# Kernel tuning notes

Measured on AMD Instinct MI355X. Metric: run time of the kernel, lower is better.

Reference implementation:

```python
"""Hybrid diffusion / flow-matching backbone: 4 interleaved post-norm (DeepNorm) layers over latent tokens with an un-noised context prefix.

Inputs:  x (BATCH, SEQ, D_MODEL) noisy latent tokens (flattened grid, row = t // GRID_W, col = t % GRID_W)
         c (BATCH, D_MODEL) per-sample conditioning vector
         ctx (BATCH, CTX_LEN, D_MODEL) context tokens, c_ctx (D_MODEL,) learned context modulation vector
         plus all per-layer parameters.
Output:  latent stream (BATCH, SEQ, D_MODEL).
Layer i uses token mixer (i mod 2): 0 = chunked gMLP spatial-gating unit, 1 = bidirectional multi-scale retention
(chunkwise recurrent form); every layer is followed by a squared-ReLU MLP. Each sub-layer: h = x*(1+scale)+shift,
x <- LayerNorm(alpha*x + gate*f(h)).
"""
import jax
import jax.numpy as jnp
from jax import lax

D_MODEL = 1024
BATCH = 32
SEQ = 2048
DEPTH = 4

GRID_W = 64
CTX_LEN = 256
N_MIXERS = 2
CHUNK_A = 128
D_A = 2 * D_MODEL
GROUPS_A = 8
RET_HEADS = 4
RET_DK = D_MODEL // RET_HEADS
RET_DV = 2 * RET_DK
RET_CHUNK = 128
QK_W = RET_HEADS * RET_DK
V_W = RET_HEADS * RET_DV
B_IN_W = 2 * QK_W + 3 * V_W
ROPE_BASE = 10000.0
D_FF = 4 * D_MODEL
LN_EPS = 1e-5
DN_ALPHA = (2 * DEPTH) ** 0.25
DN_BETA = (8 * DEPTH) ** -0.25
N_A_LAYERS = (DEPTH + 1) // 2
N_B_LAYERS = DEPTH // 2


def _layernorm(x, g, b):
    x32 = x.astype(jnp.float32)
    mu = jnp.mean(x32, -1, keepdims=True)
    var = jnp.mean(jnp.square(x32 - mu), -1, keepdims=True)
    return ((x32 - mu) * lax.rsqrt(var + LN_EPS)).astype(x.dtype) * g + b


def _headnorm(y):
    mu = jnp.mean(y, -1, keepdims=True)
    var = jnp.mean(jnp.square(y - mu), -1, keepdims=True)
    return (y - mu) * lax.rsqrt(var + LN_EPS)


def _sq_relu_mlp(h, w1, w2):
    return jnp.square(jax.nn.relu(h @ w1)) @ w2


def _chunk_gmlp(h, w_in, b_in, ln_g, ln_b, w_s, b_s, w_out):
    bn, L, _ = h.shape
    z = jax.nn.gelu(h @ w_in + b_in, approximate=False)
    u, v = z[..., :D_A], z[..., D_A:]
    v = _layernorm(v, ln_g, ln_b)
    v = v.reshape(bn, L // CHUNK_A, CHUNK_A, GROUPS_A, D_A // GROUPS_A)
    s = jnp.einsum('gij,bnjgc->bnigc', w_s, v) + b_s.T[:, :, None]
    return (u * s.reshape(bn, L, D_A)) @ w_out


def _rope_2d_tables(L, dtype):
    t = jnp.arange(L)
    row = (t // GRID_W).astype(jnp.float32)
    col = (t % GRID_W).astype(jnp.float32)
    n_freq = RET_DK // 4
    inv = ROPE_BASE ** (-jnp.arange(n_freq, dtype=jnp.float32) / n_freq)
    ang = jnp.concatenate([row[:, None] * inv, col[:, None] * inv], -1)
    return jnp.cos(ang).astype(dtype), jnp.sin(ang).astype(dtype)


def _rope(t, cos, sin):
    half = t.shape[-1] // 2
    t1, t2 = t[..., :half], t[..., half:]
    cs, sn = cos[None, :, None, :], sin[None, :, None, :]
    return jnp.concatenate([t1 * cs - t2 * sn, t1 * sn + t2 * cs], -1)


def _retention_scan(q, k, v, log_gamma, s0):
    '''Chunkwise-recurrent retention in one direction.
    q, k: (B, L, H, Dk); v: (B, L, H, Dv); log_gamma: (H,) float32; s0: (B, H, Dk, Dv) float32.
    Returns outputs (B, L, H, Dv) float32 and final state (B, H, Dk, Dv).'''
    bn, L, H, _ = q.shape
    dv = v.shape[-1]
    C = RET_CHUNK
    n = L // C
    pos = jnp.arange(C, dtype=jnp.float32)
    diff = pos[:, None] - pos[None, :]
    decay_in = jnp.where(diff[None] >= 0, jnp.exp(log_gamma[:, None, None] * jnp.maximum(diff, 0.0)[None]), 0.0)
    xi = jnp.exp(log_gamma[None, :] * (pos[:, None] + 1.0))
    zeta = jnp.exp(log_gamma[None, :] * (C - 1.0 - pos[:, None]))
    gamma_c = jnp.exp(log_gamma * C)

    def to_chunks(t):
        return t.astype(jnp.float32).reshape(bn, n, C, H, t.shape[-1]).swapaxes(0, 1)

    def step(S, qkv):
        qc, kc, vc = qkv
        scores = jnp.einsum('bihd,bjhd->bhij', qc, kc) * decay_in[None]
        intra = jnp.einsum('bhij,bjhe->bihe', scores, vc)
        inter = jnp.einsum('bihd,bhde->bihe', qc, S) * xi[None, :, :, None]
        S = S * gamma_c[None, :, None, None] + jnp.einsum('bjhd,bjhe->bhde', kc * zeta[None, :, :, None], vc)
        return S, intra + inter

    S, out = lax.scan(step, s0, (to_chunks(q), to_chunks(k), to_chunks(v)))
    return out.swapaxes(0, 1).reshape(bn, L, H, dv), S


def _retention_out(o_f, o_b, g_f, g_b, w_out):
    y = _headnorm(o_f) * jax.nn.silu(g_f.astype(jnp.float32)) + _headnorm(o_b) * jax.nn.silu(g_b.astype(jnp.float32))
    bn, L = y.shape[:2]
    return y.reshape(bn, L, V_W).astype(w_out.dtype) @ w_out


def _split_heads(p, bn, L):
    q = p[..., :QK_W].reshape(bn, L, RET_HEADS, RET_DK)
    k = p[..., QK_W:2 * QK_W].reshape(bn, L, RET_HEADS, RET_DK) * (RET_DK ** -0.5)
    v = p[..., 2 * QK_W:2 * QK_W + V_W].reshape(bn, L, RET_HEADS, RET_DV)
    return q, k, v


def _gates(p, bn, L):
    o = 2 * QK_W + V_W
    g_f = p[..., o:o + V_W].reshape(bn, L, RET_HEADS, RET_DV)
    g_b = p[..., o + V_W:o + 2 * V_W].reshape(bn, L, RET_HEADS, RET_DV)
    return g_f, g_b


def _retention_mixer(h_l, h_c, w_in, decay_p, w_out, need_ctx_out):
    bn, L, _ = h_l.shape
    lc = h_c.shape[1]
    log_gamma = jnp.log1p(-jnp.exp(decay_p.astype(jnp.float32)))
    flip = lambda t: jnp.flip(t, 1)

    p_c = h_c @ (w_in if need_ctx_out else w_in[:, :2 * QK_W + V_W])
    q_c, k_c, v_c = _split_heads(p_c, bn, lc)
    s0 = jnp.zeros((bn, RET_HEADS, RET_DK, RET_DV), jnp.float32)
    of_c, s_f = _retention_scan(q_c, k_c, v_c, log_gamma[0], s0)
    ob_c, s_b = _retention_scan(flip(q_c), flip(k_c), flip(v_c), log_gamma[1], s0)

    p_l = h_l @ w_in
    q_l, k_l, v_l = _split_heads(p_l, bn, L)
    cos, sin = _rope_2d_tables(L, q_l.dtype)
    q_l, k_l = _rope(q_l, cos, sin), _rope(k_l, cos, sin)
    of_l, _ = _retention_scan(q_l, k_l, v_l, log_gamma[0], s_f)
    ob_l, _ = _retention_scan(flip(q_l), flip(k_l), flip(v_l), log_gamma[1], s_b)
    gf_l, gb_l = _gates(p_l, bn, L)
    y_l = _retention_out(of_l, flip(ob_l), gf_l, gb_l, w_out)
    if need_ctx_out:
        gf_c, gb_c = _gates(p_c, bn, lc)
        y_c = _retention_out(of_c, flip(ob_c), gf_c, gb_c, w_out)
    else:
        y_c = None
    return y_l, y_c


def setup_inputs(seed: int = 0) -> dict:
    key = jax.random.key(seed)
    ks = jax.random.split(key, 26)
    f32 = jnp.float32

    def nrm(k, shape, scale=1.0):
        return jax.random.normal(k, shape, f32) * scale

    h_idx = jnp.arange(RET_HEADS, dtype=f32)
    decay_base = -(5.0 + h_idx) * jnp.log(2.0)
    return {
        'x': nrm(ks[0], (BATCH, SEQ, D_MODEL)),
        'c': nrm(ks[1], (BATCH, D_MODEL)),
        'ctx': nrm(ks[2], (BATCH, CTX_LEN, D_MODEL)),
        'c_ctx': nrm(ks[3], (D_MODEL,)),
        'ada_w': nrm(ks[4], (DEPTH, D_MODEL, 6 * D_MODEL), D_MODEL ** -0.5),
        'ada_b': nrm(ks[5], (DEPTH, 6 * D_MODEL), 0.02),
        'ln1_g': 1.0 + nrm(ks[6], (DEPTH, D_MODEL), 0.02),
        'ln1_b': nrm(ks[7], (DEPTH, D_MODEL), 0.02),
        'ln2_g': 1.0 + nrm(ks[8], (DEPTH, D_MODEL), 0.02),
        'ln2_b': nrm(ks[9], (DEPTH, D_MODEL), 0.02),
        'ffn_w1': nrm(ks[10], (DEPTH, D_MODEL, D_FF), D_MODEL ** -0.5),
        'ffn_w2': nrm(ks[11], (DEPTH, D_FF, D_MODEL), D_FF ** -0.5 * DN_BETA),
        'a_w_in': nrm(ks[12], (N_A_LAYERS, D_MODEL, 2 * D_A), D_MODEL ** -0.5),
        'a_b_in': nrm(ks[13], (N_A_LAYERS, 2 * D_A), 0.02),
        'a_ln_g': 1.0 + nrm(ks[14], (N_A_LAYERS, D_A), 0.02),
        'a_ln_b': nrm(ks[15], (N_A_LAYERS, D_A), 0.02),
        'a_w_s': nrm(ks[16], (N_A_LAYERS, GROUPS_A, CHUNK_A, CHUNK_A), CHUNK_A ** -0.5),
        'a_b_s': 1.0 + nrm(ks[17], (N_A_LAYERS, GROUPS_A, CHUNK_A), 0.02),
        'a_w_out': nrm(ks[18], (N_A_LAYERS, D_A, D_MODEL), D_A ** -0.5 * DN_BETA),
        'b_w_in': nrm(ks[19], (N_B_LAYERS, D_MODEL, B_IN_W), D_MODEL ** -0.5),
        'b_decay': jnp.broadcast_to(decay_base, (N_B_LAYERS, 2, RET_HEADS)) + nrm(ks[20], (N_B_LAYERS, 2, RET_HEADS), 0.05),
        'b_w_out': nrm(ks[21], (N_B_LAYERS, V_W, D_MODEL), V_W ** -0.5 * DN_BETA),
    }


def reference(x, c, ctx, c_ctx, ada_w, ada_b, ln1_g, ln1_b, ln2_g, ln2_b, ffn_w1, ffn_w2,
              a_w_in, a_b_in, a_ln_g, a_ln_b, a_w_s, a_b_s, a_w_out, b_w_in, b_decay, b_w_out):
    sc = jax.nn.silu(c)
    scc = jax.nn.silu(c_ctx)
    for i in range(DEPTH):
        need_ctx_out = i < DEPTH - 1
        mod_l = sc @ ada_w[i] + ada_b[i]
        sh1, s1, g1, sh2, s2, g2 = jnp.split(mod_l[:, None, :], 6, axis=-1)
        mod_c = scc @ ada_w[i] + ada_b[i]
        sh1c, s1c, g1c, sh2c, s2c, g2c = jnp.split(mod_c, 6, axis=-1)
        j = i // N_MIXERS
        h_l = x * (1.0 + s1) + sh1
        if i % N_MIXERS == 0:
            y_l = _chunk_gmlp(h_l, a_w_in[j], a_b_in[j], a_ln_g[j], a_ln_b[j], a_w_s[j], a_b_s[j], a_w_out[j])
            if need_ctx_out:
                y_c = _chunk_gmlp(ctx * (1.0 + s1c) + sh1c, a_w_in[j], a_b_in[j], a_ln_g[j], a_ln_b[j],
                                  a_w_s[j], a_b_s[j], a_w_out[j])
        else:
            y_l, y_c = _retention_mixer(h_l, ctx * (1.0 + s1c) + sh1c, b_w_in[j], b_decay[j], b_w_out[j],
                                        need_ctx_out)
        x = _layernorm(DN_ALPHA * x + g1 * y_l, ln1_g[i], ln1_b[i])
        x = _layernorm(DN_ALPHA * x + g2 * _sq_relu_mlp(x * (1.0 + s2) + sh2, ffn_w1[i], ffn_w2[i]),
                       ln2_g[i], ln2_b[i])
        if need_ctx_out:
            ctx = _layernorm(DN_ALPHA * ctx + g1c * y_c, ln1_g[i], ln1_b[i])
            ctx = _layernorm(DN_ALPHA * ctx + g2c * _sq_relu_mlp(ctx * (1.0 + s2c) + sh2c, ffn_w1[i], ffn_w2[i]),
                             ln2_g[i], ln2_b[i])
    return x
```

## Files before the change

### kernel.hip

```cpp
#include <hip/hip_runtime.h>
#include <hip/hip_cooperative_groups.h>
#include <cstdio>
#include <cstdint>
#include <cstddef>
namespace pg8 {
#define PG8_LAS __attribute__((address_space(3)))
typedef unsigned short bf16_t;
typedef short bf16x8 __attribute__((ext_vector_type(8)));
typedef float f32x4 __attribute__((ext_vector_type(4)));
typedef unsigned u32x4 __attribute__((ext_vector_type(4)));
constexpr int BM = 256, BK = 64, HALF = 128, HTB = HALF * BK * 2  , STAGE_BYTES = 8 * HTB, NXCD = 8, WGM = 8;

__host__ __device__ __forceinline__ int lds_byte(int r, int c) { const int st = (r >> 4) * 2 + (c >> 5), rr = r & 15, cc = c & 31, ob = rr * 64 + cc * 2; return st * 1024 + (ob ^ (((ob >> 9) & 1) << 5)); }
__host__ __device__ __forceinline__ void stage_rc(int b, int& R, int& C) { const int st = b / 1024, sb = b % 1024, swz = sb ^ (((sb >> 9) & 1) << 5); R = (st >> 1) * 16 + swz / 64; C = (st & 1) * 32 + (swz % 64) / 2; }
__host__ __device__ __forceinline__ int perm32(int rho) { const int n = rho >> 4, i = rho & 15; return 8 * (i >> 2) + 4 * n + (i & 3); }

struct Unit { int pm, pn; };
struct Gemm { const bf16_t* A; const bf16_t* Bt; int K, lda, ldb; };


__device__ __forceinline__ unsigned cvt_pk_bf16(float lo, float hi) { unsigned r; asm volatile("v_cvt_pk_bf16_f32 %0, %1, %2" : "=v"(r) : "v"(lo), "v"(hi)); return r; }
typedef float f32x2 __attribute__((ext_vector_type(2)));
__device__ __forceinline__ f32x2 gelu_pk(f32x2 v) {
    const f32x2 av = __builtin_elementwise_abs(v), d = av * 0.2316418882f + 1.0f;
// ... 104 lines not shown
#pragma unroll
            for (int b = 0; b < 2; ++b)
#pragma unroll
                for (int m = 0; m < 4; ++m)
#pragma unroll
                    for (int n = 0; n < 2; ++n) acc[a][b][m][n] = (f32x4){0.f, 0.f, 0.f, 0.f};
        cur = nxt; cA = nA; cB = nB; ++ui;
        if constexpr (ALIGN_EPI) { if (wr == 1) PG8_BAR; }
    }
    PG8_WAIT_V(0);
    if constexpr (!ALIGN_EPI) { if (wr == 0) PG8_BAR; }
    PG8_BAR;
    if constexpr (Epi::AFTER_DRAIN) { E.fused(acc, cur, wr, wc, fr, fq, lds, wid, lane); S.done(cur); }
#undef PG8_SA
#undef PG8_SB
#undef PG8_STAGE
#undef PG8_LDA
#undef PG8_LDB
#undef PG8_MMA
#undef PG8_WAIT_V
#undef PG8_WAIT_L
#undef PG8_BAR
#undef PG8_SCHED
}
}

namespace cg = cooperative_groups;
using pg8::bf16_t; using pg8::bf16x8; using pg8::f32x4; using pg8::u32x4; using pg8::f32x2; using pg8::Unit; using pg8::cvt_pk_bf16;
#define LAS __attribute__((address_space(3)))
typedef short s16x4 __attribute__((ext_vector_type(4)));
typedef unsigned u32x2 __attribute__((ext_vector_type(2)));

constexpr int DM = 1024, NB = 32, RPB = 2304, MT = NB * RPB;
constexpr int HROWS = MT / 2;
constexpr int NTHR = 512, LDS_BYTES = 147456;
constexpr float LN_EPS = 1e-5f;
constexpr float DN_ALPHA = 1.6817928305074290f;

constexpr size_t SZ_W4 = (size_t)4096 * 1024 * 2;
constexpr size_t WS_MOD = 4096;
constexpr size_t WS_ROPE = WS_MOD + (size_t)4 * 33 * 6144 * 4;
constexpr size_t WS_CX = WS_ROPE + (size_t)2 * 2048 * 128 * 4;
constexpr size_t WS_WA_IN = WS_CX + (size_t)32 * 256 * 1024 * 4;
constexpr size_t WS_WA_OUT = WS_WA_IN + 2 * SZ_W4;
constexpr size_t WS_WB_QKV = WS_WA_OUT + SZ_W4;
constexpr size_t WS_WB_GATE = WS_WB_QKV + 2 * SZ_W4;
constexpr size_t WS_WB_OUT = WS_WB_GATE + 2 * SZ_W4;
constexpr size_t WS_W1 = WS_WB_OUT + SZ_W4;
constexpr size_t WS_W2 = WS_W1 + 4 * SZ_W4;
constexpr size_t WS_WS = WS_W2 + 4 * SZ_W4;
constexpr size_t WS_H = WS_WS + (size_t)2 * 8 * 128 * 128 * 2;
constexpr size_t WS_Z = WS_H + (size_t)MT * 1024 * 2;
constexpr size_t WS_ST = WS_Z + (size_t)MT * 4096 * 2;
constexpr size_t WS_END = WS_ST + (size_t)HROWS * 128 * 4;

struct Params {
    const float *x, *c, *ctx, *c_ctx, *ada_w, *ada_b, *ln1_g, *ln1_b, *ln2_g, *ln2_b, *ffn_w1, *ffn_w2, *a_w_in, *a_b_in, *a_ln_g, *a_ln_b, *a_w_s, *a_b_s, *a_w_out, *b_w_in, *b_decay, *b_w_out;
    float* out; unsigned char* ws;
};
typedef const unsigned long long __attribute__((address_space(4)))* KP64;
__device__ __forceinline__ Params kparams() {
    Params r;
#if defined(__HIP_DEVICE_COMPILE__)
    KP64 kp = (KP64)__builtin_amdgcn_kernarg_segment_ptr(); asm volatile("" : "+s"(kp));
    unsigned long long* d = (unsigned long long*)&r;
#pragma unroll
    for (int i = 0; i < (int)(sizeof(Params) / 8); ++i) d[i] = kp[i];
#endif
    return r;
}

__device__ __forceinline__ float bflo(unsigned w) { return __uint_as_float(w << 16); }
__device__ __forceinline__ float bfhi(unsigned w) { return __uint_as_float(w & 0xffff0000u); }
__device__ __forceinline__ float silu_f(float x) { return x / (1.f + __expf(-x)); }
__device__ __forceinline__ float wave_sum(float v) {
#pragma unroll
    for (int o = 32; o >= 1; o >>= 1) v += __shfl_xor(v, o);
    return v;
}
__device__ __forceinline__ f32x4 mfma16(bf16x8 a, bf16x8 b, f32x4 c) { return __builtin_amdgcn_mfma_f32_16x16x32_bf16(a, b, c, 0, 0, 0); }
__device__ __forceinline__ bf16x8 frag_tr(const LAS unsigned char* T, int ld, int k0, int x0, int lane) {
    const int fq = lane >> 4, li = lane & 15, q = li >> 2, p = li & 3;
    const LAS unsigned char* a = T + (k0 + 8 * fq + q) * ld + (x0 + 4 * p) * 2;
    const s16x4 lo = __builtin_amdgcn_ds_read_tr16_b64_v4i16((LAS s16x4*)a);
    const s16x4 hi = __builtin_amdgcn_ds_read_tr16_b64_v4i16((LAS s16x4*)(a + 4 * ld));
    bf16x8 r; r[0] = lo[0]; r[1] = lo[1]; r[2] = lo[2]; r[3] = lo[3]; r[4] = hi[0]; r[5] = hi[1]; r[6] = hi[2]; r[7] = hi[3];
    return r;
}
__device__ __forceinline__ bf16x8 frag_row(const LAS unsigned char* T, int ld, int x0, int k0, int lane) {
    return *(const LAS bf16x8*)(T + (x0 + (lane & 15)) * ld + (k0 + 8 * (lane >> 4)) * 2);
}
__device__ __forceinline__ u32x2 pack4(f32x4 v) { u32x2 w; w.x = cvt_pk_bf16(v[0], v[1]); w.y = cvt_pk_bf16(v[2], v[3]); return w; }

struct Sched {
    int nM, nN, nwg, G, c, pm_off, skip;
    __device__ void init(int nM_, int nN_, int G_, int c_, int pm_off_, int skip_) { nM = nM_; nN = nN_; nwg = nM * nN; G = G_; c = c_; pm_off = pm_off_; skip = skip_; }
    __device__ bool next(int i, Unit& u) const {
        const long L = (long)i * G + c; if (L >= nwg) return false;
        int wgid = (int)L; { const int q = nwg / pg8::NXCD, r = nwg % pg8::NXCD, xcd = wgid % pg8::NXCD, off = wgid / pg8::NXCD; wgid = (xcd < r ? xcd * (q + 1) : r * (q + 1) + (xcd - r) * q) + off; }
        const int nig = pg8::WGM * nN, gid = wgid / nig, fm = gid * pg8::WGM, gsz = (nM - fm) < pg8::WGM ? (nM - fm) : pg8::WGM;
        int pm = fm + ((wgid % nig) % gsz); u.pn = (wgid % nig) / gsz;
        if (skip) pm = (pm >> 3) * 9 + 1 + (pm & 7);
        u.pm = pm + pm_off; return true;
    }
    __device__ __forceinline__ void a_ready(const Unit&) const {}
    __device__ __forceinline__ void done(const Unit&) const {}
};

template <int ACT> struct EpiAct {
    static constexpr bool PERM = true, AFTER_DRAIN = false;
    bf16_t* O; int ldc; const float* bias;
    __device__ __forceinline__ void operator()(const f32x4 (&acc)[2][2][4][2], const Unit& u, int wr, int wc, int fr, int fq) const {
        const int row0 = u.pm * 256 + wr * 64 + fr, col0 = u.pn * 256 + wc * 32 + 8 * fq;
        f32x4 bv[2][2];
#pragma unroll
        for (int bj = 0; bj < 2; ++bj)
#pragma unroll
            for (int n = 0; n < 2; ++n) bv[bj][n] = (ACT == 1) ? *(const f32x4*)(bias + col0 + bj * 128 + 4 * n) : (f32x4){0.f, 0.f, 0.f, 0.f};
#pragma unroll
        for (int ai = 0; ai < 2; ++ai)
#pragma unroll
            for (int m = 0; m < 4; ++m) { bf16_t* rowp = O + (size_t)(row0 + ai * 128 + m * 16) * ldc + col0;
#pragma unroll
                for (int bj = 0; bj < 2; ++bj) { f32x4 v0 = acc[ai][bj][m][0], v1 = acc[ai][bj][m][1];
                    if (ACT == 1) { v0 = v0 + bv[bj][0]; v1 = v1 + bv[bj][1];
                        f32x2 a = pg8::gelu_pk((f32x2){v0[0], v0[1]}), b = pg8::gelu_pk((f32x2){v0[2], v0[3]}), c = pg8::gelu_pk((f32x2){v1[0], v1[1]}), d = pg8::gelu_pk((f32x2){v1[2], v1[3]});
                        v0 = (f32x4){a.x, a.y, b.x, b.y}; v1 = (f32x4){c.x, c.y, d.x, d.y}; }
                    if (ACT == 2) {
#pragma unroll
                        for (int j = 0; j < 4; ++j) { const float p0 = fmaxf(v0[j], 0.f), p1 = fmaxf(v1[j], 0.f); v0[j] = p0 * p0; v1[j] = p1 * p1; } }
                    u32x4 w; w.x = cvt_pk_bf16(v0[0], v0[1]); w.y = cvt_pk_bf16(v0[2], v0[3]); w.z = cvt_pk_bf16(v1[0], v1[1]); w.w = cvt_pk_bf16(v1[2], v1[3]);
                    *(u32x4*)(rowp + bj * 128) = w; } }
    }
};
struct EpiQKV {
    static constexpr bool PERM = true, AFTER_DRAIN = false;
    bf16_t* O; const float* rc; const float* rs;
    __device__ __forceinline__ void operator()(const f32x4 (&acc)[2][2][4][2], const Unit& u, int wr, int wc, int fr, int fq) const {
        const int pb = u.pm % 9, kind = u.pn >> 2;
        const bool rope = (pb != 0) && (kind < 2);
        const float sc = (kind == 1) ? 0.0625f : 1.f;
        const int row0 = u.pm * 256 + wr * 64 + fr, col0 = u.pn * 256 + wc * 32 + 8 * fq, i0 = wc * 32 + 8 * fq;
#pragma unroll
        for (int ai = 0; ai < 2; ++ai)
#pragma unroll
            for (int m = 0; m < 4; ++m) {
// ... 29 lines not shown
                for (int d = 0; d < 2; ++d) {
                    const f32x4 p0 = *(const f32x4*)(sp + d * 16), p1 = *(const f32x4*)(sp + d * 16 + 4), p2 = *(const f32x4*)(sp + d * 16 + 8), p3 = *(const f32x4*)(sp + d * 16 + 12);
                    const float s = (p0[0] + p0[2]) + (p1[0] + p1[2]) + (p2[0] + p2[2]) + (p3[0] + p3[2]);
                    const float q = (p0[1] + p0[3]) + (p1[1] + p1[3]) + (p2[1] + p2[3]) + (p3[1] + p3[3]);
                    const float mu = s * (1.f / 512.f); const float var = fmaxf(q * (1.f / 512.f) - mu * mu, 0.f);
                    mean[d] = mu; rstd[d] = 1.0f / sqrtf(var + LN_EPS);
                }
                bf16_t* op = O + row * 4096 + ch0;
                const u32x4 of = *(const u32x4*)op, ob = *(const u32x4*)(op + 2048);
                float y[8];
#pragma unroll
                for (int e = 0; e < 8; ++e) {
                    const unsigned wf = of[e >> 1], wb = ob[e >> 1];
                    const float vf = (e & 1) ? bfhi(wf) : bflo(wf), vb = (e & 1) ? bfhi(wb) : bflo(wb);
                    const float gf = acc[ai][0][m][e >> 2][e & 3], gb = acc[ai][1][m][e >> 2][e & 3];
                    y[e] = (vf - mean[0]) * rstd[0] * silu_f(gf) + (vb - mean[1]) * rstd[1] * silu_f(gb);
                }
                u32x4 w; w.x = cvt_pk_bf16(y[0], y[1]); w.y = cvt_pk_bf16(y[2], y[3]); w.z = cvt_pk_bf16(y[4], y[5]); w.w = cvt_pk_bf16(y[6], y[7]);
                *(u32x4*)op = w;
            }
    }
};

template <class Epi> __device__ __forceinline__ void run_gemm(LAS unsigned char* lds, const bf16_t* A, int lda, const bf16_t* Bt, int K, int nM, int nN, int pm_off, int skip, const Epi& E) {
    pg8::Gemm g{A, Bt, K, lda, K}; Sched S; S.init(nM, nN, (int)gridDim.x, (int)blockIdx.x, pm_off, skip);
    pg8::gemm_phase<Epi, Sched, true, true>(lds, g, S, E);
}

__device__ __forceinline__ void conv_tile(LAS unsigned char* lds, const float* src, int ld, int col0, int k0, int n0, bf16_t* dst, int Kdst, bool gate, int tid) {
    LAS bf16_t* T = (LAS bf16_t*)lds;
#pragma unroll
    for (int it = 0; it < 2; ++it) {
        const int kk = (tid >> 4) + 32 * it, n4 = (tid & 15) * 4;
        const f32x4 v = *(const f32x4*)(src + (size_t)(k0 + kk) * ld + col0 + n0 + n4);
        const unsigned p01 = cvt_pk_bf16(v[0], v[1]), p23 = cvt_pk_bf16(v[2], v[3]);
        T[(n4 + 0) * 72 + kk] = (bf16_t)(p01 & 0xffffu); T[(n4 + 1) * 72 + kk] = (bf16_t)(p01 >> 16);
        T[(n4 + 2) * 72 + kk] = (bf16_t)(p23 & 0xffffu); T[(n4 + 3) * 72 + kk] = (bf16_t)(p23 >> 16);
    }
    __syncthreads();
    {
        const int n = tid >> 3, kc = (tid & 7) * 8;
        const u32x4 val = *(const LAS u32x4*)(T + n * 72 + kc);
        int nn = n0 + n;
        if (gate) { const int dir = nn >> 11, ch = nn & 2047; nn = (ch >> 7) * 256 + dir * 128 + (ch & 127); }
        *(u32x4*)(dst + (size_t)nn * Kdst + k0 + kc) = val;
    }
    __syncthreads();
}

__device__ __forceinline__ void prologue0(LAS unsigned char* lds) {
    const Params p = kparams();
    int tid = threadIdx.x; asm volatile("" : "+v"(tid));
    unsigned char* ws = p.ws;
    constexpr int N_MOD = 48, N_CONV = 16384, N_WS = 64, N_ROPE = 64, N_ITEMS = N_MOD + N_CONV + N_WS + N_ROPE;
    for (int it = blockIdx.x; it < N_ITEMS; it += gridDim.x) {
        if (it < N_MOD) {
            const int l = it / 12, n = (it - l * 12) * 512 + tid;
            LAS float* sct = (LAS float*)lds;
            float acc[36];
            const float b0 = p.ada_b[l * 6144 + n];
#pragma unroll
            for (int r = 0; r < 36; ++r) acc[r] = b0;
            for (int kh = 0; kh < 2; ++kh) {
                __syncthreads();
                for (int idx = tid; idx < 36 * 512; idx += NTHR) {
                    const int r = idx >> 9, kk = idx & 511;
                    float v = 0.f;
                    if (r < 32) v = silu_f(p.c[r * 1024 + kh * 512 + kk]); else if (r == 32) v = silu_f(p.c_ctx[kh * 512 + kk]);
                    sct[kk * 36 + r] = v;
                }
                __syncthreads();
                const float* wp = p.ada_w + ((size_t)l * 1024 + kh * 512) * 6144 + n;
#pragma unroll 4
                for (int kk = 0; kk < 512; ++kk) {
                    const float w = wp[(size_t)kk * 6144];
#pragma unroll
                    for (int r4 = 0; r4 < 9; ++r4) {
                        const f32x4 s = *(const LAS f32x4*)(sct + kk * 36 + r4 * 4);
                        acc[r4 * 4 + 0] += s[0] * w; acc[r4 * 4 + 1] += s[1] * w; acc[r4 * 4 + 2] += s[2] * w; acc[r4 * 4 + 3] += s[3] * w;
                    }
                }
            }
            float* mod = (float*)(ws + WS_MOD);
#pragma unroll
            for (int r = 0; r < 33; ++r) mod[((size_t)l * 33 + r) * 6144 + n] = acc[r];
            __syncthreads();
        } else if (it < N_MOD + N_CONV) {
            const int T = it - N_MOD;
            const float* src; int ld, col0 = 0, kt, nt, Kdst; bf16_t* dst; bool gate = false;
            if (T < 2048) { const int j = T >> 10, t = T & 1023; kt = t >> 6; nt = t & 63; src = p.a_w_in + (size_t)j * 1024 * 4096; ld = 4096; dst = (bf16_t*)(ws + WS_WA_IN + j * SZ_W4); Kdst = 1024; }
            else if (T < 3072) { const int T2 = T - 2048, j = T2 >> 9, t = T2 & 511; kt = t >> 4; nt = t & 15; src = p.a_w_out + (size_t)j * 2048 * 1024; ld = 1024; dst = (bf16_t*)(ws + WS_WA_OUT + j * (SZ_W4 / 2)); Kdst = 2048; }
            else if (T < 5120) { const int T2 = T - 3072, j = T2 >> 10, t = T2 & 1023; kt = t >> 6; nt = t & 63; src = p.b_w_in + (size_t)j * 1024 * 8192; ld = 8192; dst = (bf16_t*)(ws + WS_WB_QKV + j * SZ_W4); Kdst = 1024; }
            else if (T < 7168) { const int T2 = T - 5120, j = T2 >> 10, t = T2 & 1023; kt = t >> 6; nt = t & 63; src = p.b_w_in + (size_t)j * 1024 * 8192; ld = 8192; col0 = 4096; dst = (bf16_t*)(ws + WS_WB_GATE + j * SZ_W4); Kdst = 1024; gate = true; }
            else if (T < 8192) { const int T2 = T - 7168, j = T2 >> 9, t = T2 & 511; kt = t >> 4; nt = t & 15; src = p.b_w_out + (size_t)j * 2048 * 1024; ld = 1024; dst = (bf16_t*)(ws + WS_WB_OUT + j * (SZ_W4 / 2)); Kdst = 2048; }
            else if (T < 12288) { const int T2 = T - 8192, l = T2 >> 10, t = T2 & 1023; kt = t >> 6; nt = t & 63; src = p.ffn_w1 + (size_t)l * 1024 * 4096; ld = 4096; dst = (bf16_t*)(ws + WS_W1 + l * SZ_W4); Kdst = 1024; }
            else { const int T2 = T - 12288, l = T2 >> 10, t = T2 & 1023; kt = t >> 4; nt = t & 15; src = p.ffn_w2 + (size_t)l * 4096 * 1024; ld = 1024; dst = (bf16_t*)(ws + WS_W2 + l * SZ_W4); Kdst = 4096; }
            conv_tile(lds, src, ld, col0, kt * 64, nt * 64, dst, Kdst, gate, tid);
        } else if (it < N_MOD + N_CONV + N_WS) {
            const int base = (it - N_MOD - N_CONV) * 4096 + tid * 8;
            const f32x4 v0 = *(const f32x4*)(p.a_w_s + base), v1 = *(const f32x4*)(p.a_w_s + base + 4);
            u32x4 w; w.x = cvt_pk_bf16(v0[0], v0[1]); w.y = cvt_pk_bf16(v0[2], v0[3]); w.z = cvt_pk_bf16(v1[0], v1[1]); w.w = cvt_pk_bf16(v1[2], v1[3]);
            *(u32x4*)((bf16_t*)(ws + WS_WS) + base) = w;
        } else {
            float* rc = (float*)(ws + WS_ROPE); float* rs = rc + 2048 * 128;
            const int base = (it - N_MOD - N_CONV - N_WS) * 4096 + tid * 8;
#pragma unroll
            for (int e = 0; e < 8; ++e) {
                const int id = base + e, t = id >> 7, i = id & 127, f = i & 63;
                const float pos = (float)((i < 64) ? (t >> 6) : (t & 63));
                const float inv = __builtin_amdgcn_exp2f(-(float)f * (13.287712379549449f / 64.f));
                const float ang = pos * inv;
                float rev = ang * 0.15915494309189535f; rev -= rintf(rev);
                rc[id] = __builtin_amdgcn_cosf(rev); rs[id] = __builtin_amdgcn_sinf(rev);
            }
        }
    }
}

__device__ __forceinline__ void prologue1() {
    const Params p = kparams();
    int tid = threadIdx.x; asm volatile("" : "+v"(tid));
    const int lane = tid & 63, wid = tid >> 6;
    const float* mod = (const float*)(p.ws + WS_MOD);
    bf16_t* H = (bf16_t*)(p.ws + WS_H);
    for (int r = blockIdx.x * 8 + wid; r < MT; r += gridDim.x * 8) {
        const int b = r / RPB, j = r - b * RPB; const bool isctx = j < 256;
        const float* xs = isctx ? p.ctx + ((size_t)b * 256 + j) * 1024 : p.x + ((size_t)b * 2048 + (j - 256)) * 1024;
        const float* mr = mod + (size_t)(isctx ? 32 : b) * 6144;
#pragma unroll
        for (int q = 0; q < 4; ++q) {
            const int col = q * 256 + lane * 4;
            const f32x4 xv = *(const f32x4*)(xs + col), sh = *(const f32x4*)(mr + col), sc = *(const f32x4*)(mr + 1024 + col);
            const f32x4 h = xv * (sc + 1.0f) + sh;
            *(u32x2*)(H + (size_t)r * 1024 + col) = pack4(h);
        }
    }
}

__device__ __forceinline__ void ln_phase(int l, int which, bool last) {
    const Params p = kparams();
    const float* xl_src = (l == 0 && which == 0) ? p.x : p.out; const float* xc_src = (l == 0 && which == 0) ? p.ctx : (const float*)(p.ws + WS_CX);
    const int gate_off = which ? 5120 : 2048; const float* lng = (which ? p.ln2_g : p.ln1_g) + l * 1024; const float* lnb = (which ? p.ln2_b : p.ln1_b) + l * 1024;
    const int l_next = which ? (last ? l : l + 1) : l, sh_off = which ? 0 : 3072, sc_off = which ? 1024 : 4096; const bool write_h = which ? !last : true, skipctx = last;
    int tid = threadIdx.x; asm volatile("" : "+v"(tid));
    const int lane = tid & 63, wid = tid >> 6;
    const float* mod = (const float*)(p.ws + WS_MOD);
    bf16_t* H = (bf16_t*)(p.ws + WS_H);
    float* CX = (float*)(p.ws + WS_CX);
    for (int r = blockIdx.x * 8 + wid; r < MT; r += gridDim.x * 8) {
        const int b = r / RPB, j = r - b * RPB; const bool isctx = j < 256;
        if (isctx && skipctx) continue;
        const size_t xo = isctx ? ((size_t)b * 256 + j) * 1024 : ((size_t)b * 2048 + (j - 256)) * 1024;
        const float* xs = (isctx ? xc_src : xl_src) + xo;
        float* xd = (isctx ? CX : p.out) + xo;
        const int mrow = isctx ? 32 : b;
        const float* gate = mod + ((size_t)l * 33 + mrow) * 6144 + gate_off;
        f32x4 t[4]; float s = 0.f;
#pragma unroll
        for (int q = 0; q < 4; ++q) {
            const int col = q * 256 + lane * 4;
            const f32x4 xv = *(const f32x4*)(xs + col), gv = *(const f32x4*)(gate + col);
            const u32x2 yw = *(const u32x2*)(H + (size_t)r * 1024 + col);
            const f32x4 yv = {bflo(yw.x), bfhi(yw.x), bflo(yw.y), bfhi(yw.y)};
            t[q] = xv * DN_ALPHA + gv * yv;
            s += (t[q][0] + t[q][1]) + (t[q][2] + t[q][3]);
        }
        const float mean = wave_sum(s) * (1.f / 1024.f);
        float v = 0.f;
#pragma unroll
        for (int q = 0; q < 4; ++q) { const f32x4 d = t[q] - mean; v += (d[0] * d[0] + d[1] * d[1]) + (d[2] * d[2] + d[3] * d[3]); }
        const float rstd = 1.0f / sqrtf(wave_sum(v) * (1.f / 1024.f) + LN_EPS);
        const float* shp = mod + ((size_t)l_next * 33 + mrow) * 6144 + sh_off;
        const float* scp = mod + ((size_t)l_next * 33 + mrow) * 6144 + sc_off;
#pragma unroll
        for (int q = 0; q < 4; ++q) {
            const int col = q * 256 + lane * 4;
            const f32x4 g4 = *(const f32x4*)(lng + col), b4 = *(const f32x4*)(lnb + col);
            const f32x4 xn = (t[q] - mean) * rstd * g4 + b4;
            *(f32x4*)(xd + col) = xn;
            if (write_h) {
                const f32x4 sh = *(const f32x4*)(shp + col), sc = *(const f32x4*)(scp + col);
                *(u32x2*)(H + (size_t)r * 1024 + col) = pack4(xn * (sc + 1.0f) + sh);
            }
        }
    }
}

__device__ __forceinline__ void gating_phase(LAS unsigned char* lds, int jl) {
    const Params p = kparams();
    int tid_ = threadIdx.x; asm volatile("" : "+v"(tid_));
    const int tid = tid_, lane = tid & 63, wid = tid >> 6, fr = lane & 15, fq = lane >> 4;
    bf16_t* Z = (bf16_t*)(p.ws + WS_Z);
    const bf16_t* Wsb = (const bf16_t*)(p.ws + WS_WS) + (size_t)jl * 8 * 128 * 128;
    const float* lng = p.a_ln_g + jl * 2048; const float* lnb = p.a_ln_b + jl * 2048; const float* bs = p.a_b_s + jl * 8 * 128;
    LAS unsigned char* VN = lds;
    LAS unsigned char* WSI = lds + 67584;
    LAS float* STAT = (LAS float*)(lds + 102400);
    const int wc2 = wid & 3, wi2 = wid >> 2;
    for (int ci = blockIdx.x; ci < MT / 128; ci += gridDim.x) {
        const size_t row0 = (size_t)ci * 128;
        for (int tt = 0; tt < 16; ++tt) {
            const int j = wid * 16 + tt;
            const bf16_t* vp = Z + (row0 + j) * 4096 + 2048 + lane * 8;
            u32x4 raw[4]; float s = 0.f;
#pragma unroll
            for (int q = 0; q < 4; ++q) { raw[q] = *(const u32x4*)(vp + q * 512);
#pragma unroll
                for (int e = 0; e < 4; ++e) s += bflo(raw[q][e]) + bfhi(raw[q][e]); }
            const float mean = wave_sum(s) * (1.f / 2048.f);
            float v = 0.f;
#pragma unroll
            for (int q = 0; q < 4; ++q)
#pragma unroll
                for (int e = 0; e < 4; ++e) { const float d0 = bflo(raw[q][e]) - mean, d1 = bfhi(raw[q][e]) - mean; v += d0 * d0 + d1 * d1; }
            const float rstd = 1.0f / sqrtf(wave_sum(v) * (1.f / 2048.f) + LN_EPS);
            if (lane == 0) { STAT[j * 2] = mean; STAT[j * 2 + 1] = rstd; }
        }
        __syncthreads();
        for (int g = 0; g < 8; ++g) {
#pragma unroll
            for (int x = 0; x < 8; ++x) {
                const int q = tid + 512 * x, j = q >> 5, cc = (q & 31) * 8;
                const u32x4 raw = *(const u32x4*)(Z + (row0 + j) * 4096 + 2048 + g * 256 + cc);
                const float mean = STAT[j * 2], rstd = STAT[j * 2 + 1];
                const f32x4 g0 = *(const f32x4*)(lng + g * 256 + cc), g1 = *(const f32x4*)(lng + g * 256 + cc + 4), b0 = *(const f32x4*)(lnb + g * 256 + cc), b1 = *(const f32x4*)(lnb + g * 256 + cc + 4);
                u32x4 w;
                w.x = cvt_pk_bf16((bflo(raw.x) - mean) * rstd * g0[0] + b0[0], (bfhi(raw.x) - mean) * rstd * g0[1] + b0[1]);
                w.y = cvt_pk_bf16((bflo(raw.y) - mean) * rstd * g0[2] + b0[2], (bfhi(raw.y) - mean) * rstd * g0[3] + b0[3]);
                w.z = cvt_pk_bf16((bflo(raw.z) - mean) * rstd * g1[0] + b1[0], (bfhi(raw.z) - mean) * rstd * g1[1] + b1[1]);
                w.w = cvt_pk_bf16((bflo(raw.w) - mean) * rstd * g1[2] + b1[2], (bfhi(raw.w) - mean) * rstd * g1[3] + b1[3]);
                *(LAS u32x4*)(VN + j * 528 + cc * 2) = w;
            }
#pragma unroll
            for (int x = 0; x < 4; ++x) {
                const int q = tid + 512 * x, i = q >> 4, jc = (q & 15) * 8;
// ... 167 lines not shown
                for (int et = 0; et < 4; ++et)
#pragma unroll
                    for (int it = 0; it < 2; ++it) accO[et][it] = mfma16(vt[et], pf[it], accO[et][it]);
                __builtin_amdgcn_sched_barrier(0);
            }
#pragma unroll
            for (int it = 0; it < 2; ++it) {
                const size_t row = row0 + (2 * wlo + it) * 16 + fr;
                float s = 0.f, q2 = 0.f;
#pragma unroll
                for (int et = 0; et < 4; ++et) {
                    const f32x4 v = accO[et][it];
                    s += (v[0] + v[1]) + (v[2] + v[3]); q2 += (v[0] * v[0] + v[1] * v[1]) + (v[2] * v[2] + v[3] * v[3]);
                    *(u32x2*)(O + row * 4096 + dir * 2048 + h * 512 + es * 128 + (4 * whi + et) * 16 + 4 * fq) = pack4(v);
                }
                s += __shfl_xor(s, 16); s += __shfl_xor(s, 32); q2 += __shfl_xor(q2, 16); q2 += __shfl_xor(q2, 32);
                if (fq == 0) *(f32x2*)(ST + ((row * 4 + h) * 2 + dir) * 16 + (es * 2 + whi) * 2) = (f32x2){s, q2};
            }
            __syncthreads();
        }
    }
}

__device__ __forceinline__ void gemm_a_in(LAS unsigned char* lds, int jl) {
    const Params p = kparams(); unsigned char* ws = p.ws;
    EpiAct<1> E{(bf16_t*)(ws + WS_Z), 4096, p.a_b_in + jl * 4096};
    run_gemm(lds, (const bf16_t*)(ws + WS_H), 1024, (const bf16_t*)(ws + WS_WA_IN + jl * SZ_W4), 1024, MT / 256, 16, 0, 0, E);
}
__device__ __forceinline__ void gemm_out(LAS unsigned char* lds, size_t w_off, int K, int hb, int mode) {
    const Params p = kparams(); unsigned char* ws = p.ws;
    EpiAct<0> E{(bf16_t*)(ws + WS_H), 1024, nullptr};
    const bf16_t* Z = (const bf16_t*)(ws + WS_Z);
    const bf16_t* A = (mode == 1 || mode == 2) ? Z + (ptrdiff_t)HROWS * 4096 - (ptrdiff_t)hb * HROWS * 4096 : Z;
    const int nM = mode == 0 ? 288 : mode == 1 ? 144 : mode == 2 ? 128 : 256;
    run_gemm(lds, A, 4096, (const bf16_t*)(ws + w_off), K, nM, 4, (mode == 1 || mode == 2) ? hb * 144 : 0, mode >= 2 ? 1 : 0, E);
}
__device__ __forceinline__ void gemm_qkv(LAS unsigned char* lds, int jl, int hb) {
    const Params p = kparams(); unsigned char* ws = p.ws;
    const float* rc = (const float*)(ws + WS_ROPE);
    EpiQKV E{(bf16_t*)(ws + WS_Z) - (ptrdiff_t)hb * HROWS * 4096, rc, rc + 2048 * 128};
    run_gemm(lds, (const bf16_t*)(ws + WS_H), 1024, (const bf16_t*)(ws + WS_WB_QKV + jl * SZ_W4), 1024, 144, 16, hb * 144, 0, E);
}
__device__ __forceinline__ void gemm_gate(LAS unsigned char* lds, int jl, int hb, bool last) {
    const Params p = kparams(); unsigned char* ws = p.ws;
    EpiGate E{(bf16_t*)(ws + WS_Z) + (ptrdiff_t)HROWS * 4096 - (ptrdiff_t)hb * HROWS * 4096, (const float*)(ws + WS_ST) - (ptrdiff_t)hb * HROWS * 128};
    run_gemm(lds, (const bf16_t*)(ws + WS_H), 1024, (const bf16_t*)(ws + WS_WB_GATE + jl * SZ_W4), 1024, last ? 128 : 144, 16, hb * 144, last ? 1 : 0, E);
}
__device__ __forceinline__ void gemm_w1(LAS unsigned char* lds, int l, bool last) {
    const Params p = kparams(); unsigned char* ws = p.ws;
    EpiAct<2> E{(bf16_t*)(ws + WS_Z), 4096, nullptr};
    run_gemm(lds, (const bf16_t*)(ws + WS_H), 1024, (const bf16_t*)(ws + WS_W1 + l * SZ_W4), 1024, last ? 256 : 288, 16, 0, last ? 1 : 0, E);
}

__global__ void __launch_bounds__(NTHR, 2) fwd_kernel(Params pdummy) {
    extern __shared__ __attribute__((aligned(16))) unsigned char smem[];
    LAS unsigned char* lds = (LAS unsigned char*)smem;
    cg::grid_group grid = cg::this_grid();
    prologue0(lds);
    grid.sync();
    prologue1();
    grid.sync();
#pragma unroll 1
    for (int l = 0; l < 4; ++l) {
        const int jl = l >> 1; const bool last = (l == 3);
        if ((l & 1) == 0) {
            gemm_a_in(lds, jl);
            grid.sync();
            gating_phase(lds, jl);
            grid.sync();
            gemm_out(lds, WS_WA_OUT + jl * (SZ_W4 / 2), 2048, 0, 0);
            grid.sync();
        } else {
#pragma unroll 1
            for (int hb = 0; hb < 2; ++hb) {
                gemm_qkv(lds, jl, hb);
                grid.sync();
                retention_phase(lds, jl);
                grid.sync();
                gemm_gate(lds, jl, hb, last);
                grid.sync();
                gemm_out(lds, WS_WB_OUT + jl * (SZ_W4 / 2), 2048, hb, last ? 2 : 1);
                grid.sync();
            }
        }
        ln_phase(l, 0, last);
        grid.sync();
        gemm_w1(lds, l, last);
        grid.sync();
        gemm_out(lds, WS_W2 + l * SZ_W4, 4096, 0, last ? 3 : 0);
        grid.sync();
        ln_phase(l, 1, last);
        if (!last) grid.sync();
    }
}

extern "C" void kernel_launch(void* const* d_in, const int* in_sizes, int n_in, void* d_out, int out_size, void* d_ws, size_t ws_size, hipStream_t stream) {
    static int grid = 0;
    if (grid == 0) {
        if (n_in != 22 || ws_size < WS_END) { fprintf(stderr, "kernel_launch: need 22 inputs and %zu bytes of workspace (got %d, %zu)\n", (size_t)WS_END, n_in, ws_size); grid = -1; return; }
        int dev = 0, cus = 0, per_cu = 0;
        (void)hipGetDevice(&dev); (void)hipDeviceGetAttribute(&cus, hipDeviceAttributeMultiprocessorCount, dev);
        if (hipFuncSetAttribute((const void*)fwd_kernel, hipFuncAttributeMaxDynamicSharedMemorySize, LDS_BYTES) != hipSuccess) fprintf(stderr, "kernel_launch: hipFuncSetAttribute failed\n");
        if (hipOccupancyMaxActiveBlocksPerMultiprocessor(&per_cu, (const void*)fwd_kernel, NTHR, LDS_BYTES) != hipSuccess || per_cu < 1) fprintf(stderr, "kernel_launch: occupancy query says %d blocks per CU\n", per_cu);
        (void)hipGetLastError();
        grid = cus > 0 ? cus : 256;
    }
    if (grid < 0) return;
    Params p{};
    const float** pp = (const float**)&p;
    for (int i = 0; i < 22; ++i) pp[i] = (const float*)d_in[i];
    p.out = (float*)d_out; p.ws = (unsigned char*)d_ws;
    void* args[] = {&p};
    const hipError_t e = hipLaunchCooperativeKernel((const void*)fwd_kernel, dim3(grid), dim3(NTHR), args, LDS_BYTES, stream);
    if (e != hipSuccess) fprintf(stderr, "kernel_launch: cooperative launch failed: %s (grid %d)\n", hipGetErrorString(e), grid);
}
```

Baseline: 15.61 ms.

## Replace grid.sync with hierarchical XCD barrier, split-K adaLN prologue, 2-row LN

Swaps the cooperative-groups grid sync for a custom two-level barrier: blocks first count in per XCD, then one leader per XCD syncs globally through atomic counters in workspace. The adaLN modulation GEMM in the prologue is split four ways along K to spread work over more blocks, and the partial sums are reduced in prologue1. The LayerNorm phase now handles two rows per wave so more loads are in flight. The change also adds REP_* macros for repeat-timing experiments, which default to 1. The barrier relies on spin loops with a timeout fallback, so it adds correctness risk.

After: 14.40 ms. -7.8%, faster.

```diff
diff --git a/kernel.hip b/kernel.hip
--- a/kernel.hip
+++ b/kernel.hip
@@ -180,7 +180,9 @@
 constexpr size_t WS_H = WS_WS + (size_t)2 * 8 * 128 * 128 * 2;
 constexpr size_t WS_Z = WS_H + (size_t)MT * 1024 * 2;
 constexpr size_t WS_ST = WS_Z + (size_t)MT * 4096 * 2;
-constexpr size_t WS_END = WS_ST + (size_t)HROWS * 128 * 4;
+constexpr size_t WS_BAR = WS_ST + (size_t)HROWS * 128 * 4;
+constexpr size_t WS_END = WS_BAR + 16384;
+constexpr int MODN = 4 * 33 * 6144;
 
 struct Params {
     const float *x, *c, *ctx, *c_ctx, *ada_w, *ada_b, *ln1_g, *ln1_b, *ln2_g, *ln2_b, *ffn_w1, *ffn_w2, *a_w_in, *a_b_in, *a_ln_g, *a_ln_b, *a_w_s, *a_b_s, *a_w_out, *b_w_in, *b_decay, *b_w_out;
@@ -220,6 +222,74 @@
 }
 __device__ __forceinline__ u32x2 pack4(f32x4 v) { u32x2 w; w.x = cvt_pk_bf16(v[0], v[1]); w.y = cvt_pk_bf16(v[2], v[3]); return w; }
 
+#define XB_TMO      128
+#define XB_XCNT(j)  (256  + 64 * (j))
+#define XB_XSUB(j)  (1280 + 64 * (j))
+#define XB_XGEN(j)  (2304 + 64 * (j))
+#define XB_TOP      3328
+#define XB_TOPGEN   3392
+#define XCD_BAR_WORDS 3456
+#define XB_SPIN_CAP (1u << 18)
+
+__device__ __forceinline__ unsigned xb_ld(unsigned* p)              { return __hip_atomic_load(p, __ATOMIC_RELAXED, __HIP_MEMORY_SCOPE_AGENT); }
+__device__ __forceinline__ unsigned xb_add(unsigned* p, unsigned v) { return __hip_atomic_fetch_add(p, v, __ATOMIC_RELAXED, __HIP_MEMORY_SCOPE_AGENT); }
+__device__ __forceinline__ unsigned xb_xcc_id() { return (unsigned)__builtin_amdgcn_s_getreg((3 << 11) | 20) & 0xFu; }
+#define XB_SPIN(cond, bar) do { unsigned _sp = 0; while (cond) { __builtin_amdgcn_s_sleep(1); \
+    if ((++_sp & 255u) == 0u) { if (xb_ld(&(bar)[XB_TMO])) break; if (_sp > XB_SPIN_CAP) { atomicAdd(&(bar)[XB_TMO], 1u); break; } } } } while (0)
+
+struct XcdBarrier {
+    unsigned* bar; unsigned x;
+    volatile LAS unsigned* st;
+};
+
+__device__ __forceinline__ XcdBarrier xcd_barrier_post(unsigned* bar, volatile LAS unsigned* st) {
+    XcdBarrier b; b.bar = bar; b.x = xb_xcc_id(); b.st = st;
+    if (threadIdx.x == 0) (void)xb_add(&bar[XB_XCNT(b.x)], 1u);
+    return b;
+}
+__device__ __forceinline__ void xcd_barrier_complete(unsigned* bar, unsigned x, unsigned& nloc, unsigned& nx) {
+    const unsigned G = gridDim.x * gridDim.y * gridDim.z;
+    unsigned sum, cnt, mine, sp = 0u;
+    for (;;) {
+        sum = 0u; cnt = 0u; mine = 0u;
+#pragma unroll
+        for (unsigned j = 0; j < 16; ++j) { const unsigned c = xb_ld(&bar[XB_XCNT(j)]); sum += c; cnt += (c > 0u) ? 1u : 0u; mine = (j == x) ? c : mine; }
+        if (sum == G) break;
+        __builtin_amdgcn_s_sleep(1);
+        if ((++sp & 255u) == 0u) { if (xb_ld(&bar[XB_TMO])) break; if (sp > XB_SPIN_CAP) { atomicAdd(&bar[XB_TMO], 1u); break; } }
+    }
+    nloc = mine > 0u ? mine : 1u; nx = cnt > 0u ? cnt : 1u;
+}
+
+__device__ __forceinline__ void xcd_barrier(const XcdBarrier& b) {
+    asm volatile("s_waitcnt vmcnt(0)" ::: "memory");
+    __syncthreads();
+    if (threadIdx.x == 0) {
+        unsigned* bar = b.bar;
+        __builtin_amdgcn_s_waitcnt(0);
+        unsigned nloc = b.st[0], nx = b.st[1];
+        if (nloc == 0u) { xcd_barrier_complete(bar, b.x, nloc, nx); b.st[0] = nloc; b.st[1] = nx; }
+        const unsigned old = xb_add(&bar[XB_XSUB(b.x)], 1u);
+        const unsigned gen = old / nloc;
+        if (old + 1u == (gen + 1u) * nloc) {
+            __builtin_amdgcn_fence(__ATOMIC_RELEASE, "agent");
+            asm volatile("s_waitcnt vmcnt(0)" ::: "memory");
+            const unsigned og = xb_add(&bar[XB_TOP], 1u);
+            const unsigned tg = og / nx;
+            if (og + 1u == (tg + 1u) * nx) xb_add(&bar[XB_TOPGEN], 1u);
+            else XB_SPIN(xb_ld(&bar[XB_TOPGEN]) == tg, bar);
+            __builtin_amdgcn_fence(__ATOMIC_ACQUIRE, "agent");
+            xb_add(&bar[XB_XGEN(b.x)], 1u);
+            asm volatile("s_waitcnt vmcnt(0)" ::: "memory");
+        } else {
+            XB_SPIN(xb_ld(&bar[XB_XGEN(b.x)]) == gen, bar);
+            __builtin_amdgcn_fence(__ATOMIC_ACQUIRE, "agent");
+            asm volatile("s_waitcnt vmcnt(0)" ::: "memory");
+        }
+    }
+    __syncthreads();
+}
+
 struct Sched {
     int nM, nN, nwg, G, c, pm_off, skip;
     __device__ void init(int nM_, int nN_, int G_, int c_, int pm_off_, int skip_) { nM = nM_; nN = nN_; nwg = nM * nN; G = G_; c = c_; pm_off = pm_off_; skip = skip_; }
@@ -355,38 +425,38 @@
     const Params p = kparams();
     int tid = threadIdx.x; asm volatile("" : "+v"(tid));
     unsigned char* ws = p.ws;
-    constexpr int N_MOD = 48, N_CONV = 16384, N_WS = 64, N_ROPE = 64, N_ITEMS = N_MOD + N_CONV + N_WS + N_ROPE;
+    constexpr int N_MOD = 192, N_CONV = 16384, N_WS = 64, N_ROPE = 64, N_ITEMS = N_MOD + N_CONV + N_WS + N_ROPE;
     for (int it = blockIdx.x; it < N_ITEMS; it += gridDim.x) {
         if (it < N_MOD) {
-            const int l = it / 12, n = (it - l * 12) * 512 + tid;
+            const int l = it / 48, rem = it - l * 48, cb = rem >> 2, kq = rem & 3, n = cb * 512 + tid;
             LAS float* sct = (LAS float*)lds;
             float acc[36];
-            const float b0 = p.ada_b[l * 6144 + n];
+            const float b0 = kq == 0 ? p.ada_b[l * 6144 + n] : 0.f;
 #pragma unroll
             for (int r = 0; r < 36; ++r) acc[r] = b0;
-            for (int kh = 0; kh < 2; ++kh) {
-                __syncthreads();
-                for (int idx = tid; idx < 36 * 512; idx += NTHR) {
-                    const int r = idx >> 9, kk = idx & 511;
-                    float v = 0.f;
-                    if (r < 32) v = silu_f(p.c[r * 1024 + kh * 512 + kk]); else if (r == 32) v = silu_f(p.c_ctx[kh * 512 + kk]);
-                    sct[kk * 36 + r] = v;
-                }
-                __syncthreads();
-                const float* wp = p.ada_w + ((size_t)l * 1024 + kh * 512) * 6144 + n;
-#pragma unroll 4
-                for (int kk = 0; kk < 512; ++kk) {
-                    const float w = wp[(size_t)kk * 6144];
+            for (int idx = tid; idx < 36 * 256; idx += NTHR) {
+                const int r = idx >> 8, kk = idx & 255;
+                float v = 0.f;
+                if (r < 32) v = silu_f(p.c[r * 1024 + kq * 256 + kk]); else if (r == 32) v = silu_f(p.c_ctx[kq * 256 + kk]);
+                sct[kk * 36 + r] = v;
+            }
+            __syncthreads();
+            const float* wp = p.ada_w + ((size_t)l * 1024 + kq * 256) * 6144 + n;
+            for (int k8 = 0; k8 < 256; k8 += 8) {
+                float w[8];
+#pragma unroll
+                for (int u = 0; u < 8; ++u) w[u] = wp[(size_t)(k8 + u) * 6144];
+#pragma unroll
+                for (int u = 0; u < 8; ++u)
 #pragma unroll
                     for (int r4 = 0; r4 < 9; ++r4) {
-                        const f32x4 s = *(const LAS f32x4*)(sct + kk * 36 + r4 * 4);
-                        acc[r4 * 4 + 0] += s[0] * w; acc[r4 * 4 + 1] += s[1] * w; acc[r4 * 4 + 2] += s[2] * w; acc[r4 * 4 + 3] += s[3] * w;
+                        const f32x4 sv = *(const LAS f32x4*)(sct + (k8 + u) * 36 + r4 * 4);
+                        acc[r4 * 4 + 0] += sv[0] * w[u]; acc[r4 * 4 + 1] += sv[1] * w[u]; acc[r4 * 4 + 2] += sv[2] * w[u]; acc[r4 * 4 + 3] += sv[3] * w[u];
                     }
-                }
-            }
-            float* mod = (float*)(ws + WS_MOD);
-#pragma unroll
-            for (int r = 0; r < 33; ++r) mod[((size_t)l * 33 + r) * 6144 + n] = acc[r];
+            }
+            float* part = (float*)(ws + WS_ST) + (size_t)kq * MODN;
+#pragma unroll
+            for (int r = 0; r < 33; ++r) part[((size_t)l * 33 + r) * 6144 + n] = acc[r];
             __syncthreads();
         } else if (it < N_MOD + N_CONV) {
             const int T = it - N_MOD;
@@ -424,16 +494,21 @@
     const Params p = kparams();
     int tid = threadIdx.x; asm volatile("" : "+v"(tid));
     const int lane = tid & 63, wid = tid >> 6;
-    const float* mod = (const float*)(p.ws + WS_MOD);
+    float* mod = (float*)(p.ws + WS_MOD);
+    const float* part = (const float*)(p.ws + WS_ST);
+    for (int i = (blockIdx.x * NTHR + tid) * 4; i < MODN; i += gridDim.x * NTHR * 4)
+        *(f32x4*)(mod + i) = (*(const f32x4*)(part + i) + *(const f32x4*)(part + MODN + i)) + (*(const f32x4*)(part + 2 * MODN + i) + *(const f32x4*)(part + 3 * MODN + i));
     bf16_t* H = (bf16_t*)(p.ws + WS_H);
     for (int r = blockIdx.x * 8 + wid; r < MT; r += gridDim.x * 8) {
         const int b = r / RPB, j = r - b * RPB; const bool isctx = j < 256;
         const float* xs = isctx ? p.ctx + ((size_t)b * 256 + j) * 1024 : p.x + ((size_t)b * 2048 + (j - 256)) * 1024;
-        const float* mr = mod + (size_t)(isctx ? 32 : b) * 6144;
+        const float* mr = part + (size_t)(isctx ? 32 : b) * 6144;
 #pragma unroll
         for (int q = 0; q < 4; ++q) {
             const int col = q * 256 + lane * 4;
-            const f32x4 xv = *(const f32x4*)(xs + col), sh = *(const f32x4*)(mr + col), sc = *(const f32x4*)(mr + 1024 + col);
+            const f32x4 xv = *(const f32x4*)(xs + col);
+            const f32x4 sh = (*(const f32x4*)(mr + col) + *(const f32x4*)(mr + MODN + col)) + (*(const f32x4*)(mr + 2 * MODN + col) + *(const f32x4*)(mr + 3 * MODN + col));
+            const f32x4 sc = (*(const f32x4*)(mr + 1024 + col) + *(const f32x4*)(mr + MODN + 1024 + col)) + (*(const f32x4*)(mr + 2 * MODN + 1024 + col) + *(const f32x4*)(mr + 3 * MODN + 1024 + col));
             const f32x4 h = xv * (sc + 1.0f) + sh;
             *(u32x2*)(H + (size_t)r * 1024 + col) = pack4(h);
         }
@@ -450,40 +525,50 @@
     const float* mod = (const float*)(p.ws + WS_MOD);
     bf16_t* H = (bf16_t*)(p.ws + WS_H);
     float* CX = (float*)(p.ws + WS_CX);
-    for (int r = blockIdx.x * 8 + wid; r < MT; r += gridDim.x * 8) {
-        const int b = r / RPB, j = r - b * RPB; const bool isctx = j < 256;
-        if (isctx && skipctx) continue;
-        const size_t xo = isctx ? ((size_t)b * 256 + j) * 1024 : ((size_t)b * 2048 + (j - 256)) * 1024;
-        const float* xs = (isctx ? xc_src : xl_src) + xo;
-        float* xd = (isctx ? CX : p.out) + xo;
-        const int mrow = isctx ? 32 : b;
-        const float* gate = mod + ((size_t)l * 33 + mrow) * 6144 + gate_off;
-        f32x4 t[4]; float s = 0.f;
-#pragma unroll
-        for (int q = 0; q < 4; ++q) {
-            const int col = q * 256 + lane * 4;
-            const f32x4 xv = *(const f32x4*)(xs + col), gv = *(const f32x4*)(gate + col);
-            const u32x2 yw = *(const u32x2*)(H + (size_t)r * 1024 + col);
-            const f32x4 yv = {bflo(yw.x), bfhi(yw.x), bflo(yw.y), bfhi(yw.y)};
-            t[q] = xv * DN_ALPHA + gv * yv;
-            s += (t[q][0] + t[q][1]) + (t[q][2] + t[q][3]);
+    const int nw = gridDim.x * 8;
+    for (int rb = blockIdx.x * 8 + wid; rb < MT; rb += 2 * nw) {
+        const float* xs[2]; float* xd[2]; int mrow[2]; bool act[2]; size_t hoff[2];
+        f32x4 t[2][4]; float s[2];
+#pragma unroll
+        for (int k = 0; k < 2; ++k) {
+            const int r = rb + k * nw; const int rr = r < MT ? r : rb;
+            const int b = rr / RPB, j = rr - b * RPB; const bool isctx = j < 256;
+            act[k] = (r < MT) && !(isctx && skipctx);
+            const size_t xo = isctx ? ((size_t)b * 256 + j) * 1024 : ((size_t)b * 2048 + (j - 256)) * 1024;
+            xs[k] = (isctx ? xc_src : xl_src) + xo; xd[k] = (isctx ? CX : p.out) + xo; mrow[k] = isctx ? 32 : b; hoff[k] = (size_t)rr * 1024;
+            const float* gate = mod + ((size_t)l * 33 + mrow[k]) * 6144 + gate_off;
+            s[k] = 0.f;
+#pragma unroll
+            for (int q = 0; q < 4; ++q) {
+                const int col = q * 256 + lane * 4;
+                const f32x4 xv = *(const f32x4*)(xs[k] + col), gv = *(const f32x4*)(gate + col);
+                const u32x2 yw = *(const u32x2*)(H + hoff[k] + col);
+                const f32x4 yv = {bflo(yw.x), bfhi(yw.x), bflo(yw.y), bfhi(yw.y)};
+                t[k][q] = xv * DN_ALPHA + gv * yv;
+                s[k] += (t[k][q][0] + t[k][q][1]) + (t[k][q][2] + t[k][q][3]);
+            }
         }
-        const float mean = wave_sum(s) * (1.f / 1024.f);
-        float v = 0.f;
-#pragma unroll
-        for (int q = 0; q < 4; ++q) { const f32x4 d = t[q] - mean; v += (d[0] * d[0] + d[1] * d[1]) + (d[2] * d[2] + d[3] * d[3]); }
-        const float rstd = 1.0f / sqrtf(wave_sum(v) * (1.f / 1024.f) + LN_EPS);
-        const float* shp = mod + ((size_t)l_next * 33 + mrow) * 6144 + sh_off;
-        const float* scp = mod + ((size_t)l_next * 33 + mrow) * 6144 + sc_off;
-#pragma unroll
-        for (int q = 0; q < 4; ++q) {
-            const int col = q * 256 + lane * 4;
-            const f32x4 g4 = *(const f32x4*)(lng + col), b4 = *(const f32x4*)(lnb + col);
-            const f32x4 xn = (t[q] - mean) * rstd * g4 + b4;
-            *(f32x4*)(xd + col) = xn;
-            if (write_h) {
-                const f32x4 sh = *(const f32x4*)(shp + col), sc = *(const f32x4*)(scp + col);
-                *(u32x2*)(H + (size_t)r * 1024 + col) = pack4(xn * (sc + 1.0f) + sh);
+#pragma unroll
+        for (int k = 0; k < 2; ++k) {
+            const float mean = wave_sum(s[k]) * (1.f / 1024.f);
+            float v = 0.f;
+#pragma unroll
+            for (int q = 0; q < 4; ++q) { const f32x4 d = t[k][q] - mean; v += (d[0] * d[0] + d[1] * d[1]) + (d[2] * d[2] + d[3] * d[3]); }
+            const float rstd = 1.0f / sqrtf(wave_sum(v) * (1.f / 1024.f) + LN_EPS);
+            const float* shp = mod + ((size_t)l_next * 33 + mrow[k]) * 6144 + sh_off;
+            const float* scp = mod + ((size_t)l_next * 33 + mrow[k]) * 6144 + sc_off;
+            if (act[k]) {
+#pragma unroll
+                for (int q = 0; q < 4; ++q) {
+                    const int col = q * 256 + lane * 4;
+                    const f32x4 g4 = *(const f32x4*)(lng + col), b4 = *(const f32x4*)(lnb + col);
+                    const f32x4 xn = (t[k][q] - mean) * rstd * g4 + b4;
+                    *(f32x4*)(xd[k] + col) = xn;
+                    if (write_h) {
+                        const f32x4 sh = *(const f32x4*)(shp + col), sc = *(const f32x4*)(scp + col);
+                        *(u32x2*)(H + hoff[k] + col) = pack4(xn * (sc + 1.0f) + sh);
+                    }
+                }
             }
         }
     }
@@ -757,45 +842,65 @@
     run_gemm(lds, (const bf16_t*)(ws + WS_H), 1024, (const bf16_t*)(ws + WS_W1 + l * SZ_W4), 1024, last ? 256 : 288, 16, 0, last ? 1 : 0, E);
 }
 
+#ifndef REP_SYNC
+#define REP_SYNC 1
+#endif
+#ifndef REP_RET
+#define REP_RET 1
+#endif
+#ifndef REP_GEMM
+#define REP_GEMM 1
+#endif
+#ifndef REP_PRO
+#define REP_PRO 1
+#endif
+#define GSYNC() do { for (int s_ = 0; s_ < REP_SYNC; ++s_) xcd_barrier(xbar); } while (0)
+#define REPG(stmt) do { for (int r_ = 0; r_ < REP_GEMM; ++r_) { stmt; } } while (0)
 __global__ void __launch_bounds__(NTHR, 2) fwd_kernel(Params pdummy) {
     extern __shared__ __attribute__((aligned(16))) unsigned char smem[];
     LAS unsigned char* lds = (LAS unsigned char*)smem;
     cg::grid_group grid = cg::this_grid();
-    prologue0(lds);
+    volatile LAS unsigned* bst = (volatile LAS unsigned*)(lds + LDS_BYTES - 16);
+    unsigned* barw;
+    { const Params p0 = kparams(); barw = (unsigned*)(p0.ws + WS_BAR);
+      if (threadIdx.x < 4) bst[threadIdx.x] = 0u;
+      if (blockIdx.x == 0) for (int i = threadIdx.x; i < XCD_BAR_WORDS; i += NTHR) barw[i] = 0u; }
+    for (int r_ = 0; r_ < REP_PRO; ++r_) prologue0(lds);
     grid.sync();
-    prologue1();
-    grid.sync();
+    const XcdBarrier xbar = xcd_barrier_post(barw, bst);
+    for (int r_ = 0; r_ < REP_PRO; ++r_) prologue1();
+    GSYNC();
 #pragma unroll 1
     for (int l = 0; l < 4; ++l) {
         const int jl = l >> 1; const bool last = (l == 3);
         if ((l & 1) == 0) {
-            gemm_a_in(lds, jl);
-            grid.sync();
+            REPG(gemm_a_in(lds, jl));
+            GSYNC();
             gating_phase(lds, jl);
-            grid.sync();
-            gemm_out(lds, WS_WA_OUT + jl * (SZ_W4 / 2), 2048, 0, 0);
-            grid.sync();
+            GSYNC();
+            REPG(gemm_out(lds, WS_WA_OUT + jl * (SZ_W4 / 2), 2048, 0, 0));
+            GSYNC();
         } else {
 #pragma unroll 1
             for (int hb = 0; hb < 2; ++hb) {
-                gemm_qkv(lds, jl, hb);
-                grid.sync();
-                retention_phase(lds, jl);
-                grid.sync();
+                REPG(gemm_qkv(lds, jl, hb));
+                GSYNC();
+                for (int r_ = 0; r_ < REP_RET; ++r_) retention_phase(lds, jl);
+                GSYNC();
                 gemm_gate(lds, jl, hb, last);
-                grid.sync();
-                gemm_out(lds, WS_WB_OUT + jl * (SZ_W4 / 2), 2048, hb, last ? 2 : 1);
-                grid.sync();
+                GSYNC();
+                REPG(gemm_out(lds, WS_WB_OUT + jl * (SZ_W4 / 2), 2048, hb, last ? 2 : 1));
+                GSYNC();
             }
         }
         ln_phase(l, 0, last);
-        grid.sync();
-        gemm_w1(lds, l, last);
-        grid.sync();
-        gemm_out(lds, WS_W2 + l * SZ_W4, 4096, 0, last ? 3 : 0);
-        grid.sync();
+        GSYNC();
+        REPG(gemm_w1(lds, l, last));
+        GSYNC();
+        REPG(gemm_out(lds, WS_W2 + l * SZ_W4, 4096, 0, last ? 3 : 0));
+        GSYNC();
         ln_phase(l, 1, last);
-        if (!last) grid.sync();
+        if (!last) GSYNC();
     }
 }
 
```
